# Performance work log

Hardware: AMD Instinct MI355X
Metric: run time of the kernel (lower is better)

## Reference

```python
"""Two layers of a chunk-causal hybrid streaming-encoder trunk.

Each layer is one sandwich-normalised mixer sub-layer:
    h = RMSNorm_pre(x)
    z = h @ W_in   (one combined projection; columns partitioned among all mixers)
    A: banded chunk attention (own chunk + 8 previous chunks of 64 frames) with a
       learned per-head relative-position bias indexed by clipped distance,
       times a SiLU gate path
    B: short gated conv  B * dwconv3_causal(C * h_b), times a SiLU gate path
    C: chunked gMLP spatial gating  u * (W_s LN(v) + b) over 128-frame chunks,
       W_s lower-triangular per channel group, times a SiLU gate path
    each branch -> D_MODEL via its own projection, merged by per-channel sigmoid
    gates computed from h, then one output projection W_out
    x <- x + RMSNorm_post(merged @ W_out)
Input  x: (BATCH, SEQ, D_MODEL) float32; per-layer parameters stacked over DEPTH.
Output: (BATCH, SEQ, D_MODEL).
"""
import jax, jax.numpy as jnp
from jax import lax
import numpy as np

D_MODEL = 2048
BATCH = 8
SEQ = 2048
DEPTH = 2

CHUNK = 64
N_PREV_CHUNKS = 8
BAND = (N_PREV_CHUNKS + 1) * CHUNK

D_ATT = D_MODEL // 2
N_HEADS_A = 16
HEAD_DIM_A = D_ATT // N_HEADS_A
MAX_REL = 256
N_REL = CHUNK + MAX_REL

D_CONV = D_MODEL // 2
CONV_WIDTH = 3

D_SGU = D_MODEL // 2
SGU_CHUNK = 128
N_GROUPS_C = 8
GROUP_CH = D_SGU // N_GROUPS_C

N_BRANCH = 3
EPS = 1e-6
NEG_INF = -1e30

SPLIT_SIZES = (D_ATT, D_ATT, D_ATT, D_ATT,
               D_CONV, D_CONV, D_CONV, D_CONV,
               D_SGU, D_SGU, D_SGU,
               N_BRANCH * D_MODEL)
IN_COLS = sum(SPLIT_SIZES)


def _rms_norm(x, g):
    xf = x.astype(jnp.float32)
    r = lax.rsqrt(jnp.mean(xf * xf, axis=-1, keepdims=True) + EPS)
    return (xf * r * g.astype(jnp.float32)).astype(x.dtype)


def _layer_norm(x, g, b):
    xf = x.astype(jnp.float32)
    mu = jnp.mean(xf, axis=-1, keepdims=True)
    var = jnp.mean(jnp.square(xf - mu), axis=-1, keepdims=True)
    y = (xf - mu) * lax.rsqrt(var + EPS) * g.astype(jnp.float32) + b.astype(jnp.float32)
    return y.astype(x.dtype)


def _band_bias(rel_bias):
    q_idx = jnp.arange(CHUNK)[:, None]
    k_idx = jnp.arange(BAND)[None, :]
    dist = q_idx + N_PREV_CHUNKS * CHUNK - k_idx
    idx = jnp.clip(dist, -(CHUNK - 1), MAX_REL) + (CHUNK - 1)
    return rel_bias[:, idx].astype(jnp.float32)


def _chunk_band_attention(q, k, v, rel_bias):
    b, s, h, dh = q.shape
    n_chunks = s // CHUNK
    pad = N_PREV_CHUNKS * CHUNK
    kp = jnp.pad(k, ((0, 0), (pad, 0), (0, 0), (0, 0)))
    vp = jnp.pad(v, ((0, 0), (pad, 0), (0, 0), (0, 0)))
    qc = q.reshape(b, n_chunks, CHUNK, h, dh).transpose(1, 0, 2, 3, 4)
    bias = _band_bias(rel_bias)
    scale = HEAD_DIM_A ** -0.5
    k_off = jnp.arange(BAND)

    def one_chunk(args):
        c, qb = args
        start = c * CHUNK
        kb = lax.dynamic_slice_in_dim(kp, start, BAND, axis=1)
        vb = lax.dynamic_slice_in_dim(vp, start, BAND, axis=1)
        sc = jnp.einsum('bqhd,bkhd->bhqk', qb, kb).astype(jnp.float32) * scale + bias
        valid = (start - pad + k_off) >= 0
        sc = jnp.where(valid[None, None, None, :], sc, NEG_INF)
        p = jax.nn.softmax(sc, axis=-1).astype(vb.dtype)
        return jnp.einsum('bhqk,bkhd->bqhd', p, vb)

    out = lax.map(one_chunk, (jnp.arange(n_chunks), qc))
    return out.transpose(1, 0, 2, 3, 4).reshape(b, s, h * dh)


def _causal_dwconv(x, w):
    return lax.conv_general_dilated(
        x, w[:, None, :].astype(x.dtype), window_strides=(1,),
        padding=[(CONV_WIDTH - 1, 0)], dimension_numbers=('NWC', 'WIO', 'NWC'),
        feature_group_count=x.shape[-1])


def _spatial_gating(u, v, ln_g, ln_b, sp_w, sp_b):
    b, s, _ = v.shape
    vn = _layer_norm(v, ln_g, ln_b)
    vg = vn.reshape(b, s // SGU_CHUNK, SGU_CHUNK, N_GROUPS_C, GROUP_CH)
    mask = jnp.tril(jnp.ones((SGU_CHUNK, SGU_CHUNK), dtype=sp_w.dtype))
    mixed = jnp.einsum('gts,bnsgc->bntgc', sp_w * mask, vg)
    mixed = mixed + sp_b.T[None, None, :, :, None]
    return u * mixed.reshape(b, s, D_SGU)


def _layer(x, pre_g, w_in, rel_bias, conv_w, ln_g, ln_b, sp_w, sp_b,
           w_a, w_b, w_c, w_out, post_g):
    b, s, _ = x.shape
    h = _rms_norm(x, pre_g)
    z = h @ w_in
    points = [int(p) for p in np.cumsum(SPLIT_SIZES)[:-1]]
    (q, k, v, g_a, gate_bb, gate_cc, h_b, g_b,
     u, v_c, g_c, m) = jnp.split(z, points, axis=-1)

    heads = lambda t: t.reshape(b, s, N_HEADS_A, HEAD_DIM_A)
    o_a = _chunk_band_attention(heads(q), heads(k), heads(v), rel_bias)
    y_a = (o_a * jax.nn.silu(g_a)) @ w_a

    o_b = gate_bb * _causal_dwconv(gate_cc * h_b, conv_w)
    y_b = (o_b * jax.nn.silu(g_b)) @ w_b

    o_c = _spatial_gating(jax.nn.gelu(u), jax.nn.gelu(v_c), ln_g, ln_b, sp_w, sp_b)
    y_c = (o_c * jax.nn.silu(g_c)) @ w_c

    gts = jax.nn.sigmoid(m.astype(jnp.float32)).astype(x.dtype)
    gt_a, gt_b, gt_c = jnp.split(gts, N_BRANCH, axis=-1)
    merged = gt_a * y_a + gt_b * y_b + gt_c * y_c
    y = merged @ w_out
    return x + _rms_norm(y, post_g)


def setup_inputs(seed: int = 0) -> dict:
    key = jax.random.key(seed)
    ks = jax.random.split(key, 16)
    L = DEPTH
    nrm = lambda k, shape, sc: jax.random.normal(k, shape, jnp.float32) * sc
    return {
        "x": nrm(ks[0], (BATCH, SEQ, D_MODEL), 1.0),
        "pre_norm": 1.0 + nrm(ks[1], (L, D_MODEL), 0.02),
        "w_in": nrm(ks[2], (L, D_MODEL, IN_COLS), D_MODEL ** -0.5),
        "rel_bias": nrm(ks[3], (L, N_HEADS_A, N_REL), 0.2),
        "conv_w": nrm(ks[4], (L, CONV_WIDTH, D_CONV), 0.5),
        "sgu_ln_g": 1.0 + nrm(ks[5], (L, D_SGU), 0.02),
        "sgu_ln_b": nrm(ks[6], (L, D_SGU), 0.02),
        "spatial_w": nrm(ks[7], (L, N_GROUPS_C, SGU_CHUNK, SGU_CHUNK), SGU_CHUNK ** -0.5),
        "spatial_b": 1.0 + nrm(ks[8], (L, N_GROUPS_C, SGU_CHUNK), 0.1),
        "w_branch_a": nrm(ks[9], (L, D_ATT, D_MODEL), D_ATT ** -0.5),
        "w_branch_b": nrm(ks[10], (L, D_CONV, D_MODEL), D_CONV ** -0.5),
        "w_branch_c": nrm(ks[11], (L, D_SGU, D_MODEL), D_SGU ** -0.5),
        "w_out": nrm(ks[12], (L, D_MODEL, D_MODEL), D_MODEL ** -0.5),
        "post_norm": 1.0 + nrm(ks[13], (L, D_MODEL), 0.02),
    }


def reference(x, pre_norm, w_in, rel_bias, conv_w, sgu_ln_g, sgu_ln_b,
              spatial_w, spatial_b, w_branch_a, w_branch_b, w_branch_c,
              w_out, post_norm):
    for i in range(DEPTH):
        x = _layer(x, pre_norm[i], w_in[i], rel_bias[i], conv_w[i],
                   sgu_ln_g[i], sgu_ln_b[i], spatial_w[i], spatial_b[i],
                   w_branch_a[i], w_branch_b[i], w_branch_c[i],
                   w_out[i], post_norm[i])
    return x
```

## Files before the change

kernel.hip:

```cpp
#include <hip/hip_runtime.h>
#include <hip/hip_cooperative_groups.h>
#include <cstdio>
#include <cstdint>
namespace cg = cooperative_groups;

#define LAS __attribute__((address_space(3)))
typedef unsigned short bf16_t;
typedef short bf16x8 __attribute__((ext_vector_type(8)));
typedef float f32x4 __attribute__((ext_vector_type(4)));
typedef float f32x2 __attribute__((ext_vector_type(2)));
typedef float f32x16 __attribute__((ext_vector_type(16)));
typedef unsigned u32x4 __attribute__((ext_vector_type(4)));
typedef unsigned u32x2 __attribute__((ext_vector_type(2)));
typedef __bf16 bf16x2_t __attribute__((ext_vector_type(2)));
typedef int i32x4 __attribute__((ext_vector_type(4)));

#ifndef MK_N_LAUNCHES
#define MK_N_LAUNCHES 1
#endif

constexpr int MT = 16384;
constexpr int SEQ = 2048;
constexpr int DM = 2048;
constexpr int NIN = 17408;
// ... 228 lines not shown
    const unsigned ldsw = (unsigned)wid * 1024u;
    const int aoff = lds_byte(wr * 64 + fr, fq * 8), boff = lds_byte(wc * 32 + fr, fq * 8);
#define PG8_SA(b, h) (((b) * 2 + (h)) * HTB)
#define PG8_SB(b, h) ((4 + (b) * 2 + (h)) * HTB)
#define PG8_STAGE(bufoff, gbase, voff) do { _Pragma("unroll") for (int _i = 0; _i < 2; ++_i) \
        __builtin_amdgcn_global_load_lds((const unsigned*)((const char*)(gbase) + (voff)[_i]), (LAS unsigned*)(lds + (bufoff) + ldsw + _i * 8192), 16, 0, 0); } while (0)
#define PG8_LDA(dst, b, h) do { _Pragma("unroll") for (int m = 0; m < 4; ++m) _Pragma("unroll") for (int k = 0; k < 2; ++k) dst[m][k] = *(const LAS bf16x8*)(lds + PG8_SA(b, h) + aoff + m * 2048 + k * 1024); } while (0)
#define PG8_LDB(dst, b, h) do { _Pragma("unroll") for (int n = 0; n < 2; ++n) _Pragma("unroll") for (int k = 0; k < 2; ++k) dst[n][k] = *(const LAS bf16x8*)(lds + PG8_SB(b, h) + boff + n * 2048 + k * 1024); } while (0)
#define PG8_MMA(ai, bj, At, Bt) do { __builtin_amdgcn_s_setprio(1); _Pragma("unroll") for (int m = 0; m < 4; ++m) _Pragma("unroll") for (int n = 0; n < 2; ++n) _Pragma("unroll") for (int k = 0; k < 2; ++k) { \
        if constexpr (I8) acc[ai][bj][m][n] = __builtin_bit_cast(f32x4, __builtin_amdgcn_mfma_i32_16x16x64_i8(__builtin_bit_cast(i32x4, Bt[n][k]), __builtin_bit_cast(i32x4, At[m][k]), __builtin_bit_cast(i32x4, acc[ai][bj][m][n]), 0, 0, 0)); \
        else acc[ai][bj][m][n] = __builtin_amdgcn_mfma_f32_16x16x32_bf16(Bt[n][k], At[m][k], acc[ai][bj][m][n], 0, 0, 0); } __builtin_amdgcn_s_setprio(0); } while (0)
#define PG8_WAIT_V(n) asm volatile("s_waitcnt vmcnt(" #n ")" ::: "memory")
#define PG8_WAIT_L(n) asm volatile("s_waitcnt lgkmcnt(" #n ")" ::: "memory")
#define PG8_BAR __builtin_amdgcn_s_barrier()
#define PG8_SCHED __builtin_amdgcn_sched_barrier(0)
    Unit cur, nxt; int ui = 0;
    if (!S.next(0, cur)) return;
    f32x4 acc[2][2][4][2];
#pragma unroll
    for (int a = 0; a < 2; ++a)
#pragma unroll
        for (int b = 0; b < 2; ++b)
#pragma unroll
            for (int m = 0; m < 4; ++m)
#pragma unroll
                for (int n = 0; n < 2; ++n) acc[a][b][m][n] = (f32x4){0.f, 0.f, 0.f, 0.f};
    bf16x8 At[4][2], B0[2][2], B1[2][2];
    const char* cA = (const char*)g.A + (size_t)cur.z * g.zA + (size_t)cur.pm * tstep; const char* cB = (const char*)g.Bt + (size_t)cur.z * g.zB + (size_t)cur.pn * tstep;
    PG8_STAGE(PG8_SB(0, 0), cB, voffB); PG8_STAGE(PG8_SB(0, 1), cB + hstep, voffB); PG8_STAGE(PG8_SA(0, 0), cA, voffA); PG8_STAGE(PG8_SA(0, 1), cA + hstep, voffA);
    if (wr == 1) PG8_BAR;
    PG8_WAIT_V(2); PG8_BAR;
    PG8_STAGE(PG8_SB(1, 0), cB + kstep, voffB); PG8_STAGE(PG8_SA(1, 0), cA + kstep, voffA); PG8_STAGE(PG8_SB(1, 1), cB + hstep + kstep, voffB);
    PG8_WAIT_V(6); PG8_BAR;
    for (;;) {
        const bool has_next = S.next(ui + 1, nxt);
        const char* nA = has_next ? (const char*)g.A + (size_t)nxt.z * g.zA + (size_t)nxt.pm * tstep : cA;
        const char* nB = has_next ? (const char*)g.Bt + (size_t)nxt.z * g.zB + (size_t)nxt.pn * tstep : cB;
        for (int t = 0; t < nt; t += 2) {
            const bool last = (t == nt - 2);
            const char* a1 = cA + (size_t)(t + 1) * kstep;
            const char* a2 = last ? nA : cA + (size_t)(t + 2) * kstep; const char* b2 = last ? nB : cB + (size_t)(t + 2) * kstep;
            const char* a3 = a2 + kstep; const char* b3 = b2 + kstep;
            PG8_LDB(B0, 0, 0); PG8_LDB(B1, 0, 1); PG8_SCHED; PG8_LDA(At, 0, 0); PG8_STAGE(PG8_SA(1, 1), a1 + hstep, voffA);
            PG8_WAIT_V(8); PG8_WAIT_L(0); PG8_BAR; PG8_MMA(0, 0, At, B0); PG8_MMA(0, 1, At, B1); PG8_BAR; PG8_SCHED;
            PG8_LDA(At, 0, 1); PG8_STAGE(PG8_SB(0, 0), b2, voffB); PG8_STAGE(PG8_SB(0, 1), b2 + hstep, voffB); PG8_STAGE(PG8_SA(0, 0), a2, voffA);
            PG8_WAIT_V(8); PG8_WAIT_L(0); PG8_BAR; PG8_MMA(1, 0, At, B0); PG8_MMA(1, 1, At, B1); PG8_BAR; PG8_SCHED;
            PG8_LDB(B0, 1, 0); PG8_LDB(B1, 1, 1); PG8_SCHED; PG8_LDA(At, 1, 0); PG8_STAGE(PG8_SA(0, 1), a2 + hstep, voffA);
            PG8_WAIT_V(8); PG8_WAIT_L(0); PG8_BAR; PG8_MMA(0, 0, At, B0); PG8_MMA(0, 1, At, B1); PG8_BAR; PG8_SCHED;
            PG8_LDA(At, 1, 1); PG8_STAGE(PG8_SB(1, 0), b3, voffB); PG8_STAGE(PG8_SB(1, 1), b3 + hstep, voffB); PG8_STAGE(PG8_SA(1, 0), a3, voffA);
            PG8_WAIT_V(8); PG8_WAIT_L(0); PG8_BAR; PG8_MMA(1, 0, At, B0); PG8_MMA(1, 1, At, B1); PG8_BAR; PG8_SCHED;
        }
        if constexpr (ALIGN_EPI) { if (wr == 0) PG8_BAR; }
        E(acc, cur, wr, wc, fr, fq);
        if (!has_next) break;
        if (E.reset(cur)) {
#pragma unroll
        for (int a = 0; a < 2; ++a)
#pragma unroll
            for (int b = 0; b < 2; ++b)
#pragma unroll
                for (int m = 0; m < 4; ++m)
#pragma unroll
                    for (int n = 0; n < 2; ++n) acc[a][b][m][n] = (f32x4){0.f, 0.f, 0.f, 0.f};
        }
        cur = nxt; cA = nA; cB = nB; ++ui;
        if constexpr (ALIGN_EPI) { if (wr == 1) PG8_BAR; }
    }
    PG8_WAIT_V(0);
    if constexpr (!ALIGN_EPI) { if (wr == 0) PG8_BAR; }
    PG8_BAR;
#undef PG8_SA
#undef PG8_SB
#undef PG8_STAGE
#undef PG8_LDA
#undef PG8_LDB
#undef PG8_MMA
#undef PG8_WAIT_V
#undef PG8_WAIT_L
#undef PG8_BAR
#undef PG8_SCHED
}
}

#define GAS __attribute__((address_space(1)))
#define RLX_AGENT __ATOMIC_RELAXED, __HIP_MEMORY_SCOPE_AGENT
#define XB_TMO      128
#define XB_XCNT(j)  (256  + 64 * (j))
#define XB_XSUB(j)  (1280 + 64 * (j))
#define XB_XGEN(j)  (2304 + 64 * (j))
#define XB_TOP      3328
#define XB_TOPGEN   3392
#define XCD_BAR_WORDS 3456
#define XB_SPIN_CAP (1u << 18)

__device__ __forceinline__ unsigned xb_ld(unsigned* p)              { return __hip_atomic_load(p, __ATOMIC_RELAXED, __HIP_MEMORY_SCOPE_AGENT); }
__device__ __forceinline__ unsigned xb_add(unsigned* p, unsigned v) { return __hip_atomic_fetch_add(p, v, __ATOMIC_RELAXED, __HIP_MEMORY_SCOPE_AGENT); }
__device__ __forceinline__ unsigned xb_xcc_id() { return (unsigned)__builtin_amdgcn_s_getreg((3 << 11) | 20) & 0xFu; }
#define XB_SPIN(cond, bar) do { unsigned _sp = 0; while (cond) { __builtin_amdgcn_s_sleep(1); \
    if ((++_sp & 255u) == 0u) { if (xb_ld(&(bar)[XB_TMO])) break; if (_sp > XB_SPIN_CAP) { atomicAdd(&(bar)[XB_TMO], 1u); break; } } } } while (0)

struct XcdBarrier {
    unsigned* bar; unsigned x;
    volatile LAS unsigned* st;
};

__device__ __forceinline__ XcdBarrier xcd_barrier_post(unsigned* bar, volatile LAS unsigned* st) {
    XcdBarrier b; b.bar = bar; b.x = xb_xcc_id(); b.st = st;
    if (threadIdx.x == 0) (void)xb_add(&bar[XB_XCNT(b.x)], 1u);
    return b;
}
__device__ __forceinline__ void xcd_barrier_complete(unsigned* bar, unsigned x, unsigned& nloc, unsigned& nx) {
    const unsigned G = gridDim.x * gridDim.y * gridDim.z;
    unsigned sum, cnt, mine, sp = 0u;
    for (;;) {
        sum = 0u; cnt = 0u; mine = 0u;
#pragma unroll
        for (unsigned j = 0; j < 16; ++j) { const unsigned c = xb_ld(&bar[XB_XCNT(j)]); sum += c; cnt += (c > 0u) ? 1u : 0u; mine = (j == x) ? c : mine; }
        if (sum == G) break;
        __builtin_amdgcn_s_sleep(1);
        if ((++sp & 255u) == 0u) { if (xb_ld(&bar[XB_TMO])) break; if (sp > XB_SPIN_CAP) { atomicAdd(&bar[XB_TMO], 1u); break; } }
    }
    nloc = mine > 0u ? mine : 1u; nx = cnt > 0u ? cnt : 1u;
}

__device__ __forceinline__ void xcd_barrier(const XcdBarrier& b) {
    asm volatile("s_waitcnt vmcnt(0)" ::: "memory");
    __syncthreads();
    if (threadIdx.x == 0) {
        unsigned* bar = b.bar;
        __builtin_amdgcn_s_waitcnt(0);
        unsigned nloc = b.st[0], nx = b.st[1];
        if (nloc == 0u) { xcd_barrier_complete(bar, b.x, nloc, nx); b.st[0] = nloc; b.st[1] = nx; }
        const unsigned old = xb_add(&bar[XB_XSUB(b.x)], 1u);
        const unsigned gen = old / nloc;
        if (old + 1u == (gen + 1u) * nloc) {
            __builtin_amdgcn_fence(__ATOMIC_RELEASE, "agent");
            asm volatile("s_waitcnt vmcnt(0)" ::: "memory");
            const unsigned og = xb_add(&bar[XB_TOP], 1u);
            const unsigned tg = og / nx;
            if (og + 1u == (tg + 1u) * nx) xb_add(&bar[XB_TOPGEN], 1u);
            else XB_SPIN(xb_ld(&bar[XB_TOPGEN]) == tg, bar);
            __builtin_amdgcn_fence(__ATOMIC_ACQUIRE, "agent");
            xb_add(&bar[XB_XGEN(b.x)], 1u);
            asm volatile("s_waitcnt vmcnt(0)" ::: "memory");
        } else {
            XB_SPIN(xb_ld(&bar[XB_XGEN(b.x)]) == gen, bar);
            __builtin_amdgcn_fence(__ATOMIC_ACQUIRE, "agent");
            asm volatile("s_waitcnt vmcnt(0)" ::: "memory");
        }
    }
    __syncthreads();
}

__device__ __forceinline__ void transpose_item(const float* __restrict__ W, int K, int N, bf16_t* __restrict__ WT, LAS float* scr, int item, int lane) {
    const int nblk = N / 32, kb = item / nblk, nb = item - kb * nblk, k0 = 64 * kb, n0 = 32 * nb;
    float tv[32];
#pragma unroll
    for (int i = 0; i < 32; ++i) { const int kk = 2 * i + (lane >> 5); tv[i] = W[(size_t)(k0 + kk) * N + n0 + (lane & 31)]; }
#pragma unroll
    for (int i = 0; i < 32; ++i) { const int kk = 2 * i + (lane >> 5); scr[kk * 33 + (lane & 31)] = tv[i]; }
    asm volatile("s_waitcnt lgkmcnt(0)" ::: "memory");
    const int c = lane & 7;
#pragma unroll
    for (int j = 0; j < 4; ++j) { const int n = (lane >> 3) + 8 * j; const LAS float* s = scr + (8 * c) * 33 + n;
        u32x4 o; o.x = pk2(s[0 * 33], s[1 * 33]); o.y = pk2(s[2 * 33], s[3 * 33]); o.z = pk2(s[4 * 33], s[5 * 33]); o.w = pk2(s[6 * 33], s[7 * 33]);
        *(u32x4*)(WT + (size_t)(n0 + n) * K + k0 + 8 * c) = o; }
    asm volatile("s_waitcnt lgkmcnt(0)" ::: "memory");
}

template <bool QUANT>
__device__ __forceinline__ void gate_weight_item(const float* __restrict__ W, int K, int N, unsigned char* __restrict__ W8, unsigned* colmax, int nbase, LAS float* scr, int item, int lane) {
    constexpr int NBG = NI8 / 32;
    const int kb = item / NBG, nb = item - kb * NBG, k0 = 64 * kb, n0 = nbase + 32 * nb;
    float tv[32];
#pragma unroll
    for (int i = 0; i < 32; ++i) { const int kk = 2 * i + (lane >> 5); tv[i] = W[(size_t)(k0 + kk) * N + n0 + (lane & 31)]; }
    if constexpr (!QUANT) {
        float mx = 0.f;
#pragma unroll
        for (int i = 0; i < 32; ++i) mx = fmaxf(mx, fabsf(tv[i]));
        mx = fmaxf(mx, __shfl_xor(mx, 32));
        if (lane < 32) atomicMax(colmax + (n0 - nbase) + lane, __float_as_uint(mx));
    } else {
        const float qs = 127.f / fmaxf(__uint_as_float(colmax[(n0 - nbase) + (lane & 31)]), 1e-30f);
#pragma unroll
        for (int i = 0; i < 32; ++i) { const int kk = 2 * i + (lane >> 5); scr[kk * 33 + (lane & 31)] = tv[i] * qs; }
        asm volatile("s_waitcnt lgkmcnt(0)" ::: "memory");
        const int n = lane >> 1, kh = (lane & 1) * 32;
        const LAS float* s = scr + kh * 33 + n;
        u32x4 o0, o1;
        o0.x = q8x4(s[0 * 33], s[1 * 33], s[2 * 33], s[3 * 33]);     o0.y = q8x4(s[4 * 33], s[5 * 33], s[6 * 33], s[7 * 33]);
        o0.z = q8x4(s[8 * 33], s[9 * 33], s[10 * 33], s[11 * 33]);   o0.w = q8x4(s[12 * 33], s[13 * 33], s[14 * 33], s[15 * 33]);
        o1.x = q8x4(s[16 * 33], s[17 * 33], s[18 * 33], s[19 * 33]); o1.y = q8x4(s[20 * 33], s[21 * 33], s[22 * 33], s[23 * 33]);
        o1.z = q8x4(s[24 * 33], s[25 * 33], s[26 * 33], s[27 * 33]); o1.w = q8x4(s[28 * 33], s[29 * 33], s[30 * 33], s[31 * 33]);
        unsigned char* dst = W8 + (size_t)(n0 - nbase + n) * K + k0 + kh;
        *(u32x4*)dst = o0; *(u32x4*)(dst + 16) = o1;
        asm volatile("s_waitcnt lgkmcnt(0)" ::: "memory");
    }
}

template <bool HAS_Y, bool WRITE_H>
__device__ __forceinline__ void row_pass(const float* __restrict__ xin, const bf16_t* __restrict__ Y, const float* __restrict__ post_g, float* xout,
                                         const float* __restrict__ pre_g, bf16_t* __restrict__ H, unsigned char* __restrict__ H8, float* __restrict__ HS, int gw, int NGW, int lane) {
    for (int row = gw; row < MT; row += NGW) {
        float xv[4][8];
#pragma unroll
        for (int j = 0; j < 4; ++j) { const int col = (j * 64 + lane) * 8; const f32x4 a = *(const f32x4*)(xin + (size_t)row * DM + col), b = *(const f32x4*)(xin + (size_t)row * DM + col + 4);
#pragma unroll
            for (int e = 0; e < 4; ++e) { xv[j][e] = a[e]; xv[j][4 + e] = b[e]; } }
        if constexpr (HAS_Y) {
            float yv[4][8]; float ss = 0.f;
#pragma unroll
            for (int j = 0; j < 4; ++j) { const int col = (j * 64 + lane) * 8; const u32x4 w = *(const u32x4*)(Y + (size_t)row * DM + col);
                yv[j][0] = bflo(w.x); yv[j][1] = bfhi(w.x); yv[j][2] = bflo(w.y); yv[j][3] = bfhi(w.y); yv[j][4] = bflo(w.z); yv[j][5] = bfhi(w.z); yv[j][6] = bflo(w.w); yv[j][7] = bfhi(w.w);
#pragma unroll
                for (int e = 0; e < 8; ++e) ss += yv[j][e] * yv[j][e]; }
            const float r = 1.0f / sqrtf(wave_sum(ss) * (1.0f / DM) + EPSN);
#pragma unroll
            for (int j = 0; j < 4; ++j) { const int col = (j * 64 + lane) * 8; const f32x4 ga = *(const f32x4*)(post_g + col), gb = *(const f32x4*)(post_g + col + 4);
#pragma unroll
                for (int e = 0; e < 4; ++e) { xv[j][e] += yv[j][e] * r * ga[e]; xv[j][4 + e] += yv[j][4 + e] * r * gb[e]; }
                *(f32x4*)(xout + (size_t)row * DM + col) = (f32x4){xv[j][0], xv[j][1], xv[j][2], xv[j][3]};
                *(f32x4*)(xout + (size_t)row * DM + col + 4) = (f32x4){xv[j][4], xv[j][5], xv[j][6], xv[j][7]}; }
        }
        if constexpr (WRITE_H) {
            float ss = 0.f;
#pragma unroll
            for (int j = 0; j < 4; ++j)
#pragma unroll
                for (int e = 0; e < 8; ++e) ss += xv[j][e] * xv[j][e];
            const float r = 1.0f / sqrtf(wave_sum(ss) * (1.0f / DM) + EPSN);
            float amax = 0.f;
#pragma unroll
            for (int j = 0; j < 4; ++j) { const int col = (j * 64 + lane) * 8; const f32x4 ga = *(const f32x4*)(pre_g + col), gb = *(const f32x4*)(pre_g + col + 4);
#pragma unroll
                for (int e = 0; e < 4; ++e) { xv[j][e] *= r * ga[e]; xv[j][4 + e] *= r * gb[e]; amax = fmaxf(amax, fmaxf(fabsf(xv[j][e]), fabsf(xv[j][4 + e]))); }
                u32x4 w; w.x = pk2(xv[j][0], xv[j][1]); w.y = pk2(xv[j][2], xv[j][3]); w.z = pk2(xv[j][4], xv[j][5]); w.w = pk2(xv[j][6], xv[j][7]);
                *(u32x4*)(H + (size_t)row * DM + col) = w; }
#pragma unroll
            for (int o = 1; o < 64; o <<= 1) amax = fmaxf(amax, __shfl_xor(amax, o));
            amax = fmaxf(amax, 1e-20f);
            const float qs = 127.f / amax;
            if (lane == 0) HS[row] = amax * (1.f / 127.f);
#pragma unroll
            for (int j = 0; j < 4; ++j) { const int col = (j * 64 + lane) * 8;
                u32x2 w8; w8.x = q8x4(xv[j][0] * qs, xv[j][1] * qs, xv[j][2] * qs, xv[j][3] * qs); w8.y = q8x4(xv[j][4] * qs, xv[j][5] * qs, xv[j][6] * qs, xv[j][7] * qs);
                *(u32x2*)(H8 + (size_t)row * DM + col) = w8; }
        }
    }
}

constexpr int ATP = 144;
constexpr int ATT_WAVE_LDS = 2 * 64 * ATP;
#define ATT_BAR() asm volatile("s_waitcnt lgkmcnt(0)\n\ts_barrier" ::: "memory")
__device__ __forceinline__ void attn_item(const bf16_t* __restrict__ Q, const bf16_t* __restrict__ Kb, const bf16_t* __restrict__ VT, const bf16_t* __restrict__ GA,
                                          bf16_t* __restrict__ OA, const LAS float* btab, LAS unsigned char* pl  , int b, int c, int h, int half, int lane) {
    const int r = lane & 31, hh = lane >> 5;
    const int rl = lane >> 3, cl = lane & 7;
    const int tokq = b * SEQ + c * 64 + half * 32;
    const int qloc = half * 32 + r;
    const int pr = (r & ~12) | ((r & 4) << 1) | ((r & 8) >> 1);
    const int jmin = c >= 8 ? 0 : 8 - c;
    const int tk0 = b * SEQ + (c - 8 + jmin) * 64;
    const bf16_t* tg = half ? VT + (size_t)(h * 64 + rl) * PT + tk0 + cl * 8 : Kb + (size_t)(tk0 + rl) * DH + h * 64 + cl * 8;
    const size_t rstep = half ? (size_t)8 * PT : (size_t)8 * DH;
    const size_t tstep = half ? (size_t)64 : (size_t)64 * DH;
    const int stoff = (half ? 64 * ATP : 0) + rl * ATP + cl * 16;
    u32x4 tr[8];
#pragma unroll
    for (int i = 0; i < 8; ++i) tr[i] = *(const u32x4*)(tg + i * rstep);
    bf16x8 qf[4];
    { const bf16_t* qp = Q + (size_t)(tokq + r) * DH + h * 64 + 8 * hh;
#pragma unroll
      for (int d0 = 0; d0 < 4; ++d0) qf[d0] = *(const bf16x8*)(qp + d0 * 16); }
    int buf = 0;
#pragma unroll
    for (int i = 0; i < 8; ++i) *(LAS u32x4*)(pl + stoff + 8 * i * ATP) = tr[i];
    tg += (jmin + 1 <= 8) ? tstep : (size_t)0;
#pragma unroll
    for (int i = 0; i < 8; ++i) tr[i] = *(const u32x4*)(tg + i * rstep);
    ATT_BAR();
    f32x16 o0, o1, cinit;
#pragma unroll
    for (int i = 0; i < 16; ++i) { o0[i] = 0.f; o1[i] = 0.f; }
    constexpr float ATT_THR = 8.f;
    float mref = 0.f, lrun = 0.f;
    const float cfar = btab[NREL - 1];
#pragma unroll
    for (int i = 0; i < 16; ++i) cinit[i] = cfar;
    for (int j = jmin; j <= 8; ++j) {
        const LAS unsigned char* kfp = pl + buf * ATT_WAVE_LDS + pr * ATP + 16 * hh;
        const LAS unsigned char* vfp = pl + buf * ATT_WAVE_LDS + 64 * ATP + r * ATP + 16 * hh;
        f32x16 s0, s1;
        if (j <= 3) {
            const bf16x8 k0 = *(const LAS bf16x8*)(kfp), k1 = *(const LAS bf16x8*)(kfp + 32 * ATP);
            s0 = MFMA32(k0, qf[0], cinit); s1 = MFMA32(k1, qf[0], cinit);
        } else {
            const LAS float* bp = btab + (qloc + 64 * (8 - j) + 63 - 8 * hh);
#pragma unroll
            for (int i = 0; i < 16; ++i) {
                const int key = (i & 3) + 4 * ((i >> 2) & 1) + 16 * (i >> 3);
                s0[i] = bp[-key] - mref; s1[i] = bp[-key - 32] - mref;
            }
            const bf16x8 k0 = *(const LAS bf16x8*)(kfp), k1 = *(const LAS bf16x8*)(kfp + 32 * ATP);
            s0 = MFMA32(k0, qf[0], s0); s1 = MFMA32(k1, qf[0], s1);
        }
#pragma unroll
        for (int d0 = 1; d0 < 4; ++d0) {
            const bf16x8 k0 = *(const LAS bf16x8*)(kfp + d0 * 32), k1 = *(const LAS bf16x8*)(kfp + 32 * ATP + d0 * 32);
            s0 = MFMA32(k0, qf[d0], s0); s1 = MFMA32(k1, qf[d0], s1);
        }
        float tmax = fmaxf(s0[0], s1[0]);
#pragma unroll
        for (int i = 1; i < 16; ++i) tmax = fmaxf(tmax, fmaxf(s0[i], s1[i]));
        tmax = fmaxf(tmax, __shfl_xor(tmax, 32));
        if (j == jmin || __any(tmax > ATT_THR)) {
            const float dl = (j == jmin) ? tmax : fmaxf(tmax, 0.f);
            mref += dl;
            const float alpha = (j == jmin) ? 1.f : __builtin_amdgcn_exp2f(-dl);
            lrun *= alpha;
#pragma unroll
            for (int i = 0; i < 16; ++i) { s0[i] -= dl; s1[i] -= dl; o0[i] *= alpha; o1[i] *= alpha; cinit[i] = cfar - mref; }
        }
        float ls = 0.f;
#pragma unroll
        for (int i = 0; i < 16; ++i) { s0[i] = __builtin_amdgcn_exp2f(s0[i]); s1[i] = __builtin_amdgcn_exp2f(s1[i]); ls += s0[i] + s1[i]; }
        lrun += ls;
#pragma unroll
        for (int s = 0; s < 2; ++s) {
            u32x4 pa, pb;
            pa.x = pk2(s0[8 * s + 0], s0[8 * s + 1]); pa.y = pk2(s0[8 * s + 2], s0[8 * s + 3]); pa.z = pk2(s0[8 * s + 4], s0[8 * s + 5]); pa.w = pk2(s0[8 * s + 6], s0[8 * s + 7]);
            pb.x = pk2(s1[8 * s + 0], s1[8 * s + 1]); pb.y = pk2(s1[8 * s + 2], s1[8 * s + 3]); pb.z = pk2(s1[8 * s + 4], s1[8 * s + 5]); pb.w = pk2(s1[8 * s + 6], s1[8 * s + 7]);
            const bf16x8 va0 = *(const LAS bf16x8*)(vfp + 32 * s), va1 = *(const LAS bf16x8*)(vfp + 32 * ATP + 32 * s);
            const bf16x8 vb0 = *(const LAS bf16x8*)(vfp + 64 + 32 * s), vb1 = *(const LAS bf16x8*)(vfp + 32 * ATP + 64 + 32 * s);
            o0 = MFMA32(va0, __builtin_bit_cast(bf16x8, pa), o0); o1 = MFMA32(va1, __builtin_bit_cast(bf16x8, pa), o1);
            o0 = MFMA32(vb0, __builtin_bit_cast(bf16x8, pb), o0); o1 = MFMA32(vb1, __builtin_bit_cast(bf16x8, pb), o1);
        }
        buf ^= 1;
#pragma unroll
        for (int i = 0; i < 8; ++i) *(LAS u32x4*)(pl + buf * ATT_WAVE_LDS + stoff + 8 * i * ATP) = tr[i];
        tg += (j + 2 <= 8) ? tstep : (size_t)0;
#pragma unroll
        for (int i = 0; i < 8; ++i) tr[i] = *(const u32x4*)(tg + i * rstep);
        ATT_BAR();
    }
    const float l = lrun + __shfl_xor(lrun, 32);
    const float inv = 1.0f / l;
    LAS unsigned char* Ot = pl + half * ATT_WAVE_LDS;
#pragma unroll
    for (int g = 0; g < 4; ++g) {
#pragma unroll
// ... 1 lines not shown
            const f32x16& o = db ? o1 : o0;
            u32x2 w; w.x = pk2(o[4 * g + 0] * inv, o[4 * g + 1] * inv); w.y = pk2(o[4 * g + 2] * inv, o[4 * g + 3] * inv);
            *(LAS u32x2*)(Ot + r * ATP + (db * 32 + 8 * g + 4 * hh) * 2) = w;
        }
    }
#pragma unroll
    for (int i = 0; i < 4; ++i) {
        const int row = rl + 8 * i;
        const size_t a = (size_t)(tokq + row) * DH + h * 64 + cl * 8;
        const u32x4 gg = *(const u32x4*)(GA + a);
        const u32x4 ov = *(const LAS u32x4*)(Ot + row * ATP + cl * 16);
        u32x4 w; w.x = pk2(bflo(ov.x) * bflo(gg.x), bfhi(ov.x) * bfhi(gg.x)); w.y = pk2(bflo(ov.y) * bflo(gg.y), bfhi(ov.y) * bfhi(gg.y));
        w.z = pk2(bflo(ov.z) * bflo(gg.z), bfhi(ov.z) * bfhi(gg.z)); w.w = pk2(bflo(ov.w) * bflo(gg.w), bfhi(ov.w) * bfhi(gg.w));
        *(u32x4*)(OA + a) = w;
    }
    ATT_BAR();
}
#undef ATT_BAR

__device__ __forceinline__ void unpack8(const u32x4 w, float* v) { v[0] = bflo(w.x); v[1] = bfhi(w.x); v[2] = bflo(w.y); v[3] = bfhi(w.y); v[4] = bflo(w.z); v[5] = bfhi(w.z); v[6] = bflo(w.w); v[7] = bfhi(w.w); }
__device__ __forceinline__ void conv_unit(const bf16_t* __restrict__ BB, const bf16_t* __restrict__ CC, const bf16_t* __restrict__ HB, const bf16_t* __restrict__ GB,
                                          bf16_t* __restrict__ OB, const float* __restrict__ cw, int unit, int tid) {
    const int cgp = tid & 127, sub = tid >> 7, ch = cgp * 8;
    const int t0 = unit * 32 + sub * 8;
    float w0[8], w1[8], w2[8];
#pragma unroll
    for (int e = 0; e < 8; ++e) { w0[e] = cw[ch + e]; w1[e] = cw[DH + ch + e]; w2[e] = cw[2 * DH + ch + e]; }
    float p2[8], p1[8];
#pragma unroll
    for (int e = 0; e < 8; ++e) { p2[e] = 0.f; p1[e] = 0.f; }
    const int tpos = t0 & (SEQ - 1);
    if (tpos >= 2) { float a[8], b[8]; unpack8(*(const u32x4*)(CC + (size_t)(t0 - 2) * DH + ch), a); unpack8(*(const u32x4*)(HB + (size_t)(t0 - 2) * DH + ch), b);
#pragma unroll
        for (int e = 0; e < 8; ++e) p2[e] = a[e] * b[e]; }
    if (tpos >= 1) { float a[8], b[8]; unpack8(*(const u32x4*)(CC + (size_t)(t0 - 1) * DH + ch), a); unpack8(*(const u32x4*)(HB + (size_t)(t0 - 1) * DH + ch), b);
#pragma unroll
        for (int e = 0; e < 8; ++e) p1[e] = a[e] * b[e]; }
#pragma unroll
    for (int i = 0; i < 8; ++i) {
        const size_t off = (size_t)(t0 + i) * DH + ch;
        float a[8], b[8], g1[8], g2[8], o[8];
        unpack8(*(const u32x4*)(CC + off), a); unpack8(*(const u32x4*)(HB + off), b); unpack8(*(const u32x4*)(BB + off), g1); unpack8(*(const u32x4*)(GB + off), g2);
#pragma unroll
        for (int e = 0; e < 8; ++e) { const float cur = a[e] * b[e]; o[e] = g1[e] * (w0[e] * p2[e] + w1[e] * p1[e] + w2[e] * cur) * g2[e]; p2[e] = p1[e]; p1[e] = cur; }
        u32x4 w; w.x = pk2(o[0], o[1]); w.y = pk2(o[2], o[3]); w.z = pk2(o[4], o[5]); w.w = pk2(o[6], o[7]);
        *(u32x4*)(OB + off) = w;
    }
}

template <int tbA, int tbB>
__device__ __forceinline__ void sgu_groups(const bf16_t* __restrict__ VCT, const bf16_t* __restrict__ U, const bf16_t* __restrict__ GC, bf16_t* __restrict__ OC,
                                           const bf16_t* __restrict__ Wbf, const float* __restrict__ spb, const float* __restrict__ lng, const float* __restrict__ lnb,
                                           int tok0, int gh, int cb, int r, int hh, const LAS float* stat, LAS unsigned char* stg, int lane) {
    for (int gi = 0; gi < 4; ++gi) {
        const int g = gh * 4 + gi;
        const int ch = g * 128 + cb * 32 + r;
        const float gg = lng[ch], bb = lnb[ch];
        const bf16_t* ap = VCT + (size_t)ch * PT + tok0 + 8 * hh;
        const bf16_t* wp = Wbf + (size_t)g * 16384 + 8 * hh;
        constexpr int NSB = (tbB + 1) * 2, NSA = (tbA + 1) * 2;
        int so = 0; asm volatile("" : "+v"(so));
        u32x4 raw[NSB]; bf16x8 wB[NSB], wA[NSA];
#pragma unroll
        for (int k = 0; k < NSB; ++k) { raw[k] = *(const u32x4*)(ap + 16 * k); wB[k] = *(const bf16x8*)(wp + (size_t)(tbB * 32 + r) * 128 + 16 * k); }
#pragma unroll
        for (int k = 0; k < NSA; ++k) wA[k] = *(const bf16x8*)(wp + (size_t)(tbA * 32 + r) * 128 + 16 * k);
        f32x16 accA, accB;
#pragma unroll
        for (int i = 0; i < 16; ++i) { accA[i] = 0.f; accB[i] = 0.f; }
#pragma unroll
        for (int k = 0; k < NSB; ++k) {
            float v[8]; unpack8(raw[k], v);
#pragma unroll
            for (int jj = 0; jj < 8; ++jj) { const float mean = stat[(16 * k + 8 * hh + jj) * 2 + so], rstd = stat[(16 * k + 8 * hh + jj) * 2 + 1 + so]; v[jj] = (v[jj] - mean) * rstd * gg + bb; }
            u32x4 af; af.x = pk2(v[0], v[1]); af.y = pk2(v[2], v[3]); af.z = pk2(v[4], v[5]); af.w = pk2(v[6], v[7]);
            accB = MFMA32(__builtin_bit_cast(bf16x8, af), wB[k], accB);
            if (k < NSA) accA = MFMA32(__builtin_bit_cast(bf16x8, af), wA[k < NSA ? k : 0], accA);
        }
#pragma unroll
        for (int which = 0; which < 2; ++which) {
            const int tb = which ? tbB : tbA; const f32x16& acc = which ? accB : accA;
            const float sbv = spb[g * 128 + tb * 32 + r];
#pragma unroll
            for (int q = 0; q < 4; ++q) {
                u32x2 w; w.x = pk2(acc[4 * q + 0] + sbv, acc[4 * q + 1] + sbv); w.y = pk2(acc[4 * q + 2] + sbv, acc[4 * q + 3] + sbv);
                *(LAS u32x2*)(stg + which * 2560 + r * 80 + (8 * q + 4 * hh) * 2) = w;
            }
        }
#pragma unroll
        for (int which = 0; which < 2; ++which) {
            const int tb = which ? tbB : tbA;
#pragma unroll
            for (int i = 0; i < 2; ++i) {
                const int t = (lane >> 2) + 16 * i, ck = lane & 3;
                const size_t a = (size_t)(tok0 + tb * 32 + t) * DH + g * 128 + cb * 32 + ck * 8;
                const u32x4 uu = *(const u32x4*)(U + a), gc = *(const u32x4*)(GC + a);
                const u32x4 mv = *(const LAS u32x4*)(stg + which * 2560 + t * 80 + ck * 16);
                u32x4 o; o.x = pk2(bflo(uu.x) * bflo(mv.x) * bflo(gc.x), bfhi(uu.x) * bfhi(mv.x) * bfhi(gc.x)); o.y = pk2(bflo(uu.y) * bflo(mv.y) * bflo(gc.y), bfhi(uu.y) * bfhi(mv.y) * bfhi(gc.y));
                o.z = pk2(bflo(uu.z) * bflo(mv.z) * bflo(gc.z), bfhi(uu.z) * bfhi(mv.z) * bfhi(gc.z)); o.w = pk2(bflo(uu.w) * bflo(mv.w) * bflo(gc.w), bfhi(uu.w) * bfhi(mv.w) * bfhi(gc.w));
                *(u32x4*)(OC + a) = o;
            }
        }
    }
}

__device__ __forceinline__ void sgu_unit(const bf16_t* __restrict__ VCT, const bf16_t* __restrict__ U, const bf16_t* __restrict__ GC, bf16_t* __restrict__ OC,
                                         const bf16_t* __restrict__ Wbf, const float* __restrict__ spb, const float* __restrict__ lng, const float* __restrict__ lnb,
                                         int b, int n, int gh, LAS unsigned char* lds, int tid) {
    const int lane = tid & 63, w = __builtin_amdgcn_readfirstlane(tid >> 6), r = lane & 31, hh = lane >> 5;
    const int tok0 = b * SEQ + n * 128;
    __syncthreads();
    LAS float* part = (LAS float*)lds;
    LAS float* stat = part + 8 * 128 * 2;
    {
        const int tl = lane & 15, cq = lane >> 4;
        const bf16_t* p = VCT + (size_t)(w * 128 + cq) * PT + tok0 + 8 * tl;
        float sm[8], sq[8];
#pragma unroll
        for (int e = 0; e < 8; ++e) { sm[e] = 0.f; sq[e] = 0.f; }
#pragma unroll 8
        for (int c4 = 0; c4 < 32; ++c4) { float v[8]; unpack8(*(const u32x4*)(p + (size_t)(c4 * 4) * PT), v);
#pragma unroll
            for (int e = 0; e < 8; ++e) { sm[e] += v[e]; sq[e] += v[e] * v[e]; } }
#pragma unroll
        for (int e = 0; e < 8; ++e) { sm[e] += __shfl_xor(sm[e], 16); sm[e] += __shfl_xor(sm[e], 32); sq[e] += __shfl_xor(sq[e], 16); sq[e] += __shfl_xor(sq[e], 32); }
        if (cq == 0) {
#pragma unroll
            for (int e = 0; e < 8; ++e) { part[(w * 128 + 8 * tl + e) * 2 + 0] = sm[e]; part[(w * 128 + 8 * tl + e) * 2 + 1] = sq[e]; }
        }
    }
    __syncthreads();
    if (tid < 128) {
        float S = 0.f, SS = 0.f;
#pragma unroll
        for (int ww = 0; ww < 8; ++ww) { S += part[(ww * 128 + tid) * 2]; SS += part[(ww * 128 + tid) * 2 + 1]; }
        const float mean = S * (1.0f / DH); const float var = fmaxf(SS * (1.0f / DH) - mean * mean, 0.f);
        stat[tid * 2] = mean; stat[tid * 2 + 1] = 1.0f / sqrtf(var + EPSN);
    }
    __syncthreads();
    LAS unsigned char* stg = lds + 16384 + w * 5120;
    if ((w >> 2) == 0) sgu_groups<0, 3>(VCT, U, GC, OC, Wbf, spb, lng, lnb, tok0, gh, w & 3, r, hh, stat, stg, lane);
    else sgu_groups<1, 2>(VCT, U, GC, OC, Wbf, spb, lng, lnb, tok0, gh, w & 3, r, hh, stat, stg, lane);
    __syncthreads();
}

struct Args { const float* in[14]; float* out; unsigned char* ws; int ph_lo, ph_hi; };
constexpr int NPH = 11;

__device__ __forceinline__ void phase_prologue(const Args& args, LAS unsigned char* lds) {
    const int tid = threadIdx.x, lane = tid & 63, wave = __builtin_amdgcn_readfirstlane(tid >> 6);
    const int G = gridDim.x, blk = blockIdx.x, gw = blk * 8 + wave, NGW = G * 8;
    unsigned char* ws = args.ws;
    LAS float* scr = (LAS float*)(lds + wave * 16384);
    constexpr int I_IN = (DM / 64) * (NIN / 32), I_BR = (DH / 64) * (DM / 32), I_OUT = (DM / 64) * (DM / 32);
    constexpr int PER_L = I_IN + 3 * I_BR + I_OUT;
    for (int it = gw; it < 2 * PER_L; it += NGW) {
        const int l = it / PER_L; int r = it - l * PER_L;
        if (r < I_IN) { const int kb = r / (NIN / 32), nb = r - kb * (NIN / 32);
            if (nb * 32 < NBF) transpose_item(args.in[2] + (size_t)l * DM * NIN, DM, NIN, (bf16_t*)(ws + WS_WIN + (size_t)l * 68 * MiB), scr, r, lane);
            else gate_weight_item<false>(args.in[2] + (size_t)l * DM * NIN, DM, NIN, nullptr, (unsigned*)(ws + WS_COLMAX) + l * NI8, NBF, scr, kb * (NI8 / 32) + (nb - NBF / 32), lane);
            continue; } r -= I_IN;
        if (r < 3 * I_BR) { const int br = r / I_BR; r -= br * I_BR; const float* src = (br == 0 ? args.in[9] : (br == 1 ? args.in[10] : args.in[11])) + (size_t)l * DH * DM;
            transpose_item(src, DH, DM, (bf16_t*)(ws + WS_WBR + (size_t)(l * 3 + br) * 4 * MiB), scr, r, lane); continue; } r -= 3 * I_BR;
        transpose_item(args.in[12] + (size_t)l * DM * DM, DM, DM, (bf16_t*)(ws + WS_WOUT + (size_t)l * 8 * MiB), scr, r, lane);
    }
    { bf16_t* wb = (bf16_t*)(ws + WS_SGUW); const float* sp_w = args.in[7];
      for (int e = blk * 512 + tid; e < 2 * 8 * 128 * 128; e += G * 512) { const int t = (e >> 7) & 127, s = e & 127; const unsigned p = pk2(sp_w[e], 0.f); wb[e] = (s <= t) ? (bf16_t)(p & 0xffffu) : (bf16_t)0; } }
    row_pass<false, true>(args.in[0], nullptr, nullptr, nullptr, args.in[1], (bf16_t*)(ws + WS_H), ws + WS_H8, (float*)(ws + WS_HS), gw, NGW, lane);
}

__device__ __forceinline__ void phase_quant(const Args& args, LAS unsigned char* lds) {
    const int tid = threadIdx.x, lane = tid & 63, wave = __builtin_amdgcn_readfirstlane(tid >> 6);
    const int gw = blockIdx.x * 8 + wave, NGW = gridDim.x * 8;
    unsigned char* ws = args.ws;
    LAS float* scr = (LAS float*)(lds + wave * 16384);
    constexpr int PER_L = (DM / 64) * (NI8 / 32);
    for (int it = gw; it < 2 * PER_L; it += NGW) {
        const int l = it / PER_L, r = it - l * PER_L;
        gate_weight_item<true>(args.in[2] + (size_t)l * DM * NIN, DM, NIN, ws + WS_W8 + (size_t)l * 18 * MiB, (unsigned*)(ws + WS_COLMAX) + l * NI8, NBF, scr, r, lane);
    }
}

template <int L> __device__ __forceinline__ void phase_in(const Args& args, LAS unsigned char* lds) {
    unsigned char* ws = args.ws;
    {
        pg8::Gemm g{(const bf16_t*)(ws + WS_H), (const bf16_t*)(ws + WS_WIN + (size_t)L * 68 * MiB), MT, NBF, DM, 0, 0};
        pg8::TileOrder<1> S; S.init(MT, NBF, gridDim.x, blockIdx.x);
        pg8::EpiIn E{ws + WS_SEG, (bf16_t*)(ws + WS_GATES), (bf16_t*)(ws + WS_VT), (bf16_t*)(ws + WS_VCT)};
        pg8::gemm_phase<pg8::EpiIn, pg8::TileOrder<1>, true>(lds, g, S, E);
    }
    {
        pg8::Gemm g{(const bf16_t*)(ws + WS_H8), (const bf16_t*)(ws + WS_W8 + (size_t)L * 18 * MiB), MT, NI8, DM / 2, 0, 0};
        pg8::TileOrder<1> S; S.init(MT, NI8, gridDim.x, blockIdx.x);
        pg8::EpiIn8 E{ws + WS_SEG, (bf16_t*)(ws + WS_GATES), (bf16_t*)(ws + WS_VCT), (const float*)(ws + WS_HS), (const float*)(ws + WS_COLMAX) + L * NI8};
        pg8::gemm_phase<pg8::EpiIn8, pg8::TileOrder<1>, true, true>(lds, g, S, E);
    }
}

template <int L> __device__ __forceinline__ void phase_mix(const Args& args, LAS unsigned char* lds) {
    const int tid = threadIdx.x, lane = tid & 63, wave = __builtin_amdgcn_readfirstlane(tid >> 6);
    const int G = gridDim.x, blk = blockIdx.x;
    unsigned char* ws = args.ws;
    const bf16_t* segb = (const bf16_t*)(ws + WS_SEG);
    bf16_t* OA = (bf16_t*)(ws + WS_O);
    constexpr size_t SE = (size_t)MT * DH;
    LAS float* btab = (LAS float*)(lds + 8 * ATT_WAVE_LDS + wave * 1536);
    LAS unsigned char* wl = lds + (wave >> 1) * (2 * ATT_WAVE_LDS);
    int cur_h = -1;
    for (int u = blk; u < 1024 + 512 + 256; u += G) {
        if (u < 1024) {
            const int hg = u & 3, b = (u >> 2) & 7, c = u >> 5;
            const int h = hg * 4 + (wave >> 1), half = wave & 1;
            if (h != cur_h) { const float* rb = args.in[3] + (size_t)(L * 16 + h) * NREL;
#pragma unroll
                for (int i = 0; i < 6; ++i) { const int idx = i * 64 + lane; btab[idx] = rb[idx < NREL ? idx : NREL - 1] * LOG2E; }
                cur_h = h; }
            attn_item(segb, segb + SE, (const bf16_t*)(ws + WS_VT), segb + 3 * SE, OA, btab, wl, b, c, h, half, lane);
        } else if (u < 1536) {
            conv_unit(segb + 4 * SE, segb + 5 * SE, segb + 6 * SE, segb + 7 * SE, OA + SE, args.in[4] + (size_t)L * 3 * DH, u - 1024, tid);
        } else {
            const int su = u - 1536; const int gh = su & 1, n = (su >> 1) & 15, b = su >> 5;
            sgu_unit((const bf16_t*)(ws + WS_VCT), segb + 8 * SE, segb + 10 * SE, OA + 2 * SE, (const bf16_t*)(ws + WS_SGUW) + (size_t)L * 8 * 16384, args.in[8] + (size_t)L * 8 * 128,
                     args.in[5] + (size_t)L * DH, args.in[6] + (size_t)L * DH, b, n, gh, lds, tid);
        }
    }
}

template <int L> __device__ __forceinline__ void phase_br(const Args& args, LAS unsigned char* lds) {
    unsigned char* ws = args.ws;
    pg8::Gemm g{(const bf16_t*)(ws + WS_O), (const bf16_t*)(ws + WS_WBR + (size_t)L * 12 * MiB), MT, DM, DH, (size_t)32 * MiB, (size_t)4 * MiB};
    pg8::TileOrder<3> S; S.init(MT, DM, gridDim.x, blockIdx.x);
    pg8::EpiMerge E{(const bf16_t*)(ws + WS_GATES), (bf16_t*)(ws + WS_MERGED16)};
    pg8::gemm_phase<pg8::EpiMerge, pg8::TileOrder<3>, true>(lds, g, S, E);
}

template <int L> __device__ __forceinline__ void phase_out(const Args& args, LAS unsigned char* lds) {
    unsigned char* ws = args.ws;
    pg8::Gemm g{(const bf16_t*)(ws + WS_MERGED16), (const bf16_t*)(ws + WS_WOUT + (size_t)L * 8 * MiB), MT, DM, DM, 0, 0};
    pg8::TileOrder<1> S; S.init(MT, DM, gridDim.x, blockIdx.x);
    pg8::EpiPlain E{(bf16_t*)(ws + WS_Y), DM};
    pg8::gemm_phase<pg8::EpiPlain, pg8::TileOrder<1>, true>(lds, g, S, E);
}

template <int L> __device__ __forceinline__ void phase_row(const Args& args) {
    const int tid = threadIdx.x, lane = tid & 63, wave = __builtin_amdgcn_readfirstlane(tid >> 6);
    const int gw = blockIdx.x * 8 + wave, NGW = gridDim.x * 8;
    unsigned char* ws = args.ws;
    if (L == 0) row_pass<true, true>(args.in[0], (const bf16_t*)(ws + WS_Y), args.in[13], args.out, args.in[1] + DM, (bf16_t*)(ws + WS_H), ws + WS_H8, (float*)(ws + WS_HS), gw, NGW, lane);
    else row_pass<true, false>(args.out, (const bf16_t*)(ws + WS_Y), args.in[13] + DM, args.out, nullptr, nullptr, nullptr, nullptr, gw, NGW, lane);
}

__global__ void __launch_bounds__(512, 2) mk_fwd(const Args args) {
    extern __shared__ __attribute__((aligned(16))) unsigned char lds_raw[];
    LAS unsigned char* lds = (LAS unsigned char*)lds_raw;
    const int lo = args.ph_lo, hi = args.ph_hi;
    volatile LAS unsigned* bst = (volatile LAS unsigned*)(lds + LDS_BYTES - 64);
    if (threadIdx.x < 2) bst[threadIdx.x] = 0u;
    __syncthreads();
    XcdBarrier xbar; xbar.bar = (unsigned*)args.ws; xbar.x = 0; xbar.st = nullptr;
    if (hi - lo > 1) xbar = xcd_barrier_post((unsigned*)args.ws, bst);
#define IN(k) (lo <= (k) && (k) < hi)
#define SEAM(k) do { if (IN((k) + 1)) xcd_barrier(xbar); } while (0)
    if (hi > NPH) cg::this_grid().sync();
    if (IN(0)) { phase_prologue(args, lds); xcd_barrier(xbar); phase_quant(args, lds); SEAM(0); }
    if (IN(1)) { phase_in<0>(args, lds); SEAM(1); }
    if (IN(2)) { phase_mix<0>(args, lds); SEAM(2); }
    if (IN(3)) { phase_br<0>(args, lds); SEAM(3); }
    if (IN(4)) { phase_out<0>(args, lds); SEAM(4); }
    if (IN(5)) { phase_row<0>(args); SEAM(5); }
    if (IN(6)) { phase_in<1>(args, lds); SEAM(6); }
    if (IN(7)) { phase_mix<1>(args, lds); SEAM(7); }
    if (IN(8)) { phase_br<1>(args, lds); SEAM(8); }
    if (IN(9)) { phase_out<1>(args, lds); SEAM(9); }
    if (IN(10)) { phase_row<1>(args); }
#undef IN
#undef SEAM
}

extern "C" void kernel_launch(void* const* d_in, const int* in_sizes, int n_in, void* d_out, int out_size, void* d_ws, size_t ws_size, hipStream_t stream) {
    static int grid = 0;
    if (grid == 0) {
        if (n_in != 14 || out_size != MT * DM || ws_size < WS_END) { fprintf(stderr, "kernel_launch: unexpected shapes (n_in %d out %d ws %zu)\n", n_in, out_size, ws_size); grid = -1; return; }
        int dev = 0, cus = 0, per_cu = 0;
        hipGetDevice(&dev);
        hipDeviceGetAttribute(&cus, hipDeviceAttributeMultiprocessorCount, dev);
        if (hipFuncSetAttribute((const void*)mk_fwd, hipFuncAttributeMaxDynamicSharedMemorySize, LDS_BYTES) != hipSuccess) { fprintf(stderr, "kernel_launch: hipFuncSetAttribute failed\n"); grid = -1; return; }
        if (hipOccupancyMaxActiveBlocksPerMultiprocessor(&per_cu, (const void*)mk_fwd, 512, LDS_BYTES) != hipSuccess || per_cu < 1) { fprintf(stderr, "kernel_launch: occupancy query says %d\n", per_cu); per_cu = 1; }
        (void)hipGetLastError();
        grid = cus * 1;
    }
    if (grid < 0) return;
    (void)hipMemsetAsync(d_ws, 0, 98304, stream);
    Args a{};
    for (int i = 0; i < 14; ++i) a.in[i] = (const float*)d_in[i];
    a.out = (float*)d_out; a.ws = (unsigned char*)d_ws;
#if MK_N_LAUNCHES == 1
    a.ph_lo = 0; a.ph_hi = NPH;
    void* kargs[] = {&a};
    hipError_t e = hipLaunchCooperativeKernel((const void*)mk_fwd, dim3(grid), dim3(512), kargs, LDS_BYTES, stream);
    if (e != hipSuccess) fprintf(stderr, "cooperative launch failed: %s (grid %d)\n", hipGetErrorString(e), grid);
#else
    for (int p = 0; p < NPH; ++p) { a.ph_lo = p; a.ph_hi = p + 1; hipLaunchKernelGGL(mk_fwd, dim3(grid), dim3(512), LDS_BYTES, stream, a); }
#endif
}
```

Measured before the change: 2.868 ms.

## Fuse gate-weight column max and int8 quantisation into one block-local pass

The gate-projection int8 quantisation no longer runs as two grid-wide passes (atomic column max, then a barrier, then quantise). Each block now owns a 32-column strip across all of K, reduces the column max in LDS, and quantises in the same pass. This removes one grid barrier and the global atomics from the prologue, and shrinks the workspace memset. In exchange each block handles a larger unit with more registers (128 floats per lane), and the work is split at block rather than wave granularity, which may balance less evenly.

```diff
diff --git a/kernel.hip b/kernel.hip
--- a/kernel.hip
+++ b/kernel.hip
@@ -404,8 +404,8 @@
     __syncthreads();
 }
 
-__device__ __forceinline__ void transpose_item(const float* __restrict__ W, int K, int N, bf16_t* __restrict__ WT, LAS float* scr, int item, int lane) {
-    const int nblk = N / 32, kb = item / nblk, nb = item - kb * nblk, k0 = 64 * kb, n0 = 32 * nb;
+__device__ __forceinline__ void transpose_item(const float* __restrict__ W, int K, int N, bf16_t* __restrict__ WT, LAS float* scr, int kb, int nb, int lane) {
+    const int k0 = 64 * kb, n0 = 32 * nb;
     float tv[32];
 #pragma unroll
     for (int i = 0; i < 32; ++i) { const int kk = 2 * i + (lane >> 5); tv[i] = W[(size_t)(k0 + kk) * N + n0 + (lane & 31)]; }
@@ -420,35 +420,46 @@
     asm volatile("s_waitcnt lgkmcnt(0)" ::: "memory");
 }
 
-template <bool QUANT>
-__device__ __forceinline__ void gate_weight_item(const float* __restrict__ W, int K, int N, unsigned char* __restrict__ W8, unsigned* colmax, int nbase, LAS float* scr, int item, int lane) {
-    constexpr int NBG = NI8 / 32;
-    const int kb = item / NBG, nb = item - kb * NBG, k0 = 64 * kb, n0 = nbase + 32 * nb;
-    float tv[32];
-#pragma unroll
-    for (int i = 0; i < 32; ++i) { const int kk = 2 * i + (lane >> 5); tv[i] = W[(size_t)(k0 + kk) * N + n0 + (lane & 31)]; }
-    if constexpr (!QUANT) {
-        float mx = 0.f;
-#pragma unroll
-        for (int i = 0; i < 32; ++i) mx = fmaxf(mx, fabsf(tv[i]));
-        mx = fmaxf(mx, __shfl_xor(mx, 32));
-        if (lane < 32) atomicMax(colmax + (n0 - nbase) + lane, __float_as_uint(mx));
-    } else {
-        const float qs = 127.f / fmaxf(__uint_as_float(colmax[(n0 - nbase) + (lane & 31)]), 1e-30f);
-#pragma unroll
-        for (int i = 0; i < 32; ++i) { const int kk = 2 * i + (lane >> 5); scr[kk * 33 + (lane & 31)] = tv[i] * qs; }
+__device__ __forceinline__ void quant_cols_unit(const float* __restrict__ W, unsigned char* __restrict__ W8, float* __restrict__ colmax, int cb, LAS unsigned char* lds, int tid) {
+    const int lane = tid & 63, w = __builtin_amdgcn_readfirstlane(tid >> 6);
+    const int n0 = NBF + 32 * cb;
+    LAS float* scr = (LAS float*)(lds + w * 16384);
+    LAS float* pm = (LAS float*)(lds + 131072);
+    float tv[4][32];
+#pragma unroll
+    for (int q = 0; q < 4; ++q) { const int k0 = 64 * (w + 8 * q);
+#pragma unroll
+        for (int i = 0; i < 32; ++i) { const int kk = 2 * i + (lane >> 5); tv[q][i] = W[(size_t)(k0 + kk) * NIN + n0 + (lane & 31)]; } }
+    float mx = 0.f;
+#pragma unroll
+    for (int q = 0; q < 4; ++q)
+#pragma unroll
+        for (int i = 0; i < 32; ++i) mx = fmaxf(mx, fabsf(tv[q][i]));
+    mx = fmaxf(mx, __shfl_xor(mx, 32));
+    if (lane < 32) pm[w * 32 + lane] = mx;
+    __syncthreads();
+    float cm = 0.f;
+#pragma unroll
+    for (int ww = 0; ww < 8; ++ww) cm = fmaxf(cm, pm[ww * 32 + (lane & 31)]);
+    if (w == 0 && lane < 32) colmax[n0 - NBF + lane] = cm;
+    const float qs = 127.f / fmaxf(cm, 1e-30f);
+    const int n = lane >> 1, kh = (lane & 1) * 32;
+#pragma unroll
+    for (int q = 0; q < 4; ++q) { const int k0 = 64 * (w + 8 * q);
+#pragma unroll
+        for (int i = 0; i < 32; ++i) { const int kk = 2 * i + (lane >> 5); scr[kk * 33 + (lane & 31)] = tv[q][i] * qs; }
         asm volatile("s_waitcnt lgkmcnt(0)" ::: "memory");
-        const int n = lane >> 1, kh = (lane & 1) * 32;
         const LAS float* s = scr + kh * 33 + n;
         u32x4 o0, o1;
         o0.x = q8x4(s[0 * 33], s[1 * 33], s[2 * 33], s[3 * 33]);     o0.y = q8x4(s[4 * 33], s[5 * 33], s[6 * 33], s[7 * 33]);
         o0.z = q8x4(s[8 * 33], s[9 * 33], s[10 * 33], s[11 * 33]);   o0.w = q8x4(s[12 * 33], s[13 * 33], s[14 * 33], s[15 * 33]);
         o1.x = q8x4(s[16 * 33], s[17 * 33], s[18 * 33], s[19 * 33]); o1.y = q8x4(s[20 * 33], s[21 * 33], s[22 * 33], s[23 * 33]);
         o1.z = q8x4(s[24 * 33], s[25 * 33], s[26 * 33], s[27 * 33]); o1.w = q8x4(s[28 * 33], s[29 * 33], s[30 * 33], s[31 * 33]);
-        unsigned char* dst = W8 + (size_t)(n0 - nbase + n) * K + k0 + kh;
+        unsigned char* dst = W8 + (size_t)(n0 - NBF + n) * DM + k0 + kh;
         *(u32x4*)dst = o0; *(u32x4*)(dst + 16) = o1;
         asm volatile("s_waitcnt lgkmcnt(0)" ::: "memory");
     }
+    __syncthreads();
 }
 
 template <bool HAS_Y, bool WRITE_H>
@@ -756,33 +767,20 @@
     const int G = gridDim.x, blk = blockIdx.x, gw = blk * 8 + wave, NGW = G * 8;
     unsigned char* ws = args.ws;
     LAS float* scr = (LAS float*)(lds + wave * 16384);
-    constexpr int I_IN = (DM / 64) * (NIN / 32), I_BR = (DH / 64) * (DM / 32), I_OUT = (DM / 64) * (DM / 32);
+    for (int cu = blk; cu < 2 * (NI8 / 32); cu += G) { const int l = cu / (NI8 / 32), cb = cu - l * (NI8 / 32);
+        quant_cols_unit(args.in[2] + (size_t)l * DM * NIN, ws + WS_W8 + (size_t)l * 18 * MiB, (float*)(ws + WS_COLMAX) + l * NI8, cb, lds, tid); }
+    constexpr int I_IN = (DM / 64) * (NBF / 32), I_BR = (DH / 64) * (DM / 32), I_OUT = (DM / 64) * (DM / 32);
     constexpr int PER_L = I_IN + 3 * I_BR + I_OUT;
     for (int it = gw; it < 2 * PER_L; it += NGW) {
         const int l = it / PER_L; int r = it - l * PER_L;
-        if (r < I_IN) { const int kb = r / (NIN / 32), nb = r - kb * (NIN / 32);
-            if (nb * 32 < NBF) transpose_item(args.in[2] + (size_t)l * DM * NIN, DM, NIN, (bf16_t*)(ws + WS_WIN + (size_t)l * 68 * MiB), scr, r, lane);
-            else gate_weight_item<false>(args.in[2] + (size_t)l * DM * NIN, DM, NIN, nullptr, (unsigned*)(ws + WS_COLMAX) + l * NI8, NBF, scr, kb * (NI8 / 32) + (nb - NBF / 32), lane);
-            continue; } r -= I_IN;
+        if (r < I_IN) { transpose_item(args.in[2] + (size_t)l * DM * NIN, DM, NIN, (bf16_t*)(ws + WS_WIN + (size_t)l * 68 * MiB), scr, r / (NBF / 32), r % (NBF / 32), lane); continue; } r -= I_IN;
         if (r < 3 * I_BR) { const int br = r / I_BR; r -= br * I_BR; const float* src = (br == 0 ? args.in[9] : (br == 1 ? args.in[10] : args.in[11])) + (size_t)l * DH * DM;
-            transpose_item(src, DH, DM, (bf16_t*)(ws + WS_WBR + (size_t)(l * 3 + br) * 4 * MiB), scr, r, lane); continue; } r -= 3 * I_BR;
-        transpose_item(args.in[12] + (size_t)l * DM * DM, DM, DM, (bf16_t*)(ws + WS_WOUT + (size_t)l * 8 * MiB), scr, r, lane);
+            transpose_item(src, DH, DM, (bf16_t*)(ws + WS_WBR + (size_t)(l * 3 + br) * 4 * MiB), scr, r / (DM / 32), r % (DM / 32), lane); continue; } r -= 3 * I_BR;
+        transpose_item(args.in[12] + (size_t)l * DM * DM, DM, DM, (bf16_t*)(ws + WS_WOUT + (size_t)l * 8 * MiB), scr, r / (DM / 32), r % (DM / 32), lane);
     }
     { bf16_t* wb = (bf16_t*)(ws + WS_SGUW); const float* sp_w = args.in[7];
       for (int e = blk * 512 + tid; e < 2 * 8 * 128 * 128; e += G * 512) { const int t = (e >> 7) & 127, s = e & 127; const unsigned p = pk2(sp_w[e], 0.f); wb[e] = (s <= t) ? (bf16_t)(p & 0xffffu) : (bf16_t)0; } }
     row_pass<false, true>(args.in[0], nullptr, nullptr, nullptr, args.in[1], (bf16_t*)(ws + WS_H), ws + WS_H8, (float*)(ws + WS_HS), gw, NGW, lane);
-}
-
-__device__ __forceinline__ void phase_quant(const Args& args, LAS unsigned char* lds) {
-    const int tid = threadIdx.x, lane = tid & 63, wave = __builtin_amdgcn_readfirstlane(tid >> 6);
-    const int gw = blockIdx.x * 8 + wave, NGW = gridDim.x * 8;
-    unsigned char* ws = args.ws;
-    LAS float* scr = (LAS float*)(lds + wave * 16384);
-    constexpr int PER_L = (DM / 64) * (NI8 / 32);
-    for (int it = gw; it < 2 * PER_L; it += NGW) {
-        const int l = it / PER_L, r = it - l * PER_L;
-        gate_weight_item<true>(args.in[2] + (size_t)l * DM * NIN, DM, NIN, ws + WS_W8 + (size_t)l * 18 * MiB, (unsigned*)(ws + WS_COLMAX) + l * NI8, NBF, scr, r, lane);
-    }
 }
 
 template <int L> __device__ __forceinline__ void phase_in(const Args& args, LAS unsigned char* lds) {
@@ -866,7 +864,7 @@
 #define IN(k) (lo <= (k) && (k) < hi)
 #define SEAM(k) do { if (IN((k) + 1)) xcd_barrier(xbar); } while (0)
     if (hi > NPH) cg::this_grid().sync();
-    if (IN(0)) { phase_prologue(args, lds); xcd_barrier(xbar); phase_quant(args, lds); SEAM(0); }
+    if (IN(0)) { phase_prologue(args, lds); SEAM(0); }
     if (IN(1)) { phase_in<0>(args, lds); SEAM(1); }
     if (IN(2)) { phase_mix<0>(args, lds); SEAM(2); }
     if (IN(3)) { phase_br<0>(args, lds); SEAM(3); }
@@ -894,7 +892,7 @@
         grid = cus * 1;
     }
     if (grid < 0) return;
-    (void)hipMemsetAsync(d_ws, 0, 98304, stream);
+    (void)hipMemsetAsync(d_ws, 0, 16384, stream);
     Args a{};
     for (int i = 0; i < 14; ++i) a.in[i] = (const float*)d_in[i];
     a.out = (float*)d_out; a.ws = (unsigned char*)d_ws;
```

After: 2.813 ms. Within noise of the previous version (-1.9%).
